# Kernel optimization log

Measured on AMD Instinct MI355X. Metric: run time of the kernel, lower is better.

The kernel has to match this reference:

```python
import math
import jax, jax.numpy as jnp
from jax import lax

D_MODEL = 4096
BATCH = 4
SEQ = 2048
DEPTH = 4
DEC_BATCH = 8
DEC_SEQ = 1
PAST_LEN = 8192
PAGE_SIZE = 128

N_A_LAYERS = DEPTH // 2
N_B_LAYERS = DEPTH - N_A_LAYERS
D_RNN = D_MODEL
LRU_BLOCKS = 16
LRU_BS = D_RNN // LRU_BLOCKS
CONV_W = 4
LRU_C = 8.0
N_HEADS = 32
HEAD_DIM = D_MODEL // N_HEADS
N_KV = 4
Q_PER_KV = N_HEADS // N_KV
CMP_BLK = 32
CMP_STRIDE = 16
CMP_HID = 2 * HEAD_DIM
SLC_BLK = 64
TOP_N = 16
WINDOW = 512
N_BUCKETS = 32
MAX_DIST = 128
GLOBAL_QBLK = 32
WIN_QBLK = 128
NEG = -1e30
BIG = 1e30
EPS = 1e-6


def rms_norm(x, g):
    xf = x.astype(jnp.float32)
    y = xf * lax.rsqrt(jnp.mean(xf * xf, axis=-1, keepdims=True) + EPS)
    return (y * g.astype(jnp.float32)).astype(x.dtype)


def rel_bucket(d):
    d = jnp.maximum(d, 0)
    n_exact = N_BUCKETS // 2
    df = jnp.maximum(d, 1).astype(jnp.float32)
    large = n_exact + (jnp.log(df / n_exact) / math.log(MAX_DIST / n_exact)
                       * (N_BUCKETS - n_exact)).astype(jnp.int32)
    large = jnp.minimum(large, N_BUCKETS - 1)
    return jnp.where(d < n_exact, d, large)


def rglru_layer(x, pos, h0, conv0, norm_g, w_in, conv_w, conv_b, w_rg, b_rg, w_ig, b_ig, lam, w_out):
    B, T, _ = x.shape
    u = rms_norm(x, norm_g) @ w_in
    xb, gate = u[..., :D_RNN], u[..., D_RNN:]
    xpad = jnp.concatenate([conv0.astype(xb.dtype), xb], axis=1)
    xc = conv_b
    for k in range(CONV_W):
        xc = xc + conv_w[k] * xpad[:, k:k + T]
    xblk = xc.reshape(B, T, LRU_BLOCKS, LRU_BS)
    r = jax.nn.sigmoid((jnp.einsum('btnd,nde->btne', xblk, w_rg).reshape(B, T, D_RNN) + b_rg).astype(jnp.float32))
    i = jax.nn.sigmoid((jnp.einsum('btnd,nde->btne', xblk, w_ig).reshape(B, T, D_RNN) + b_ig).astype(jnp.float32))
    log_a = -LRU_C * r * jax.nn.softplus(-lam.astype(jnp.float32))
    a = jnp.exp(log_a)
    mult = jnp.where((pos == 0)[None, :, None], 1.0, jnp.sqrt(-jnp.expm1(2.0 * log_a)))
    b_in = mult * i * xc.astype(jnp.float32)

    def step(h, ab):
        h = ab[0] * h + ab[1]
        return h, h

    h_last, hs = lax.scan(step, h0.astype(jnp.float32), (a.transpose(1, 0, 2), b_in.transpose(1, 0, 2)))
    hs = hs.transpose(1, 0, 2).astype(x.dtype)
    y = (hs * jax.nn.silu(gate)) @ w_out
    return x + y, h_last.astype(h0.dtype), xpad[:, T:].astype(conv0.dtype)


def shared_kv_rows(x, kv_norm, w_kv):
    B, T, _ = x.shape
    kv = (rms_norm(x, kv_norm) @ w_kv).reshape(B, T, 3, 2, N_KV, HEAD_DIM)
    return kv[:, :, 0], kv[:, :, 1], kv[:, :, 2]


def global_context(cmp_rows, slc_rows, k_norm, cmp_pos, w_cmp1, w_cmp2):
    L = cmp_rows.shape[1]
    n_cmp = (L - CMP_BLK) // CMP_STRIDE + 1
    n_slc = -(-L // SLC_BLK)
    idx = jnp.arange(n_cmp)[:, None] * CMP_STRIDE + jnp.arange(CMP_BLK)[None, :]
    blk = cmp_rows[:, idx] + cmp_pos.transpose(1, 0, 2)[None, None, :, :, None, :]
    hid = jax.nn.silu(jnp.einsum('bnlsgd,sldh->bsgnh', blk, w_cmp1))
    comp = jnp.einsum('bsgnh,shd->bsgnd', hid, w_cmp2)
    kc = rms_norm(comp[:, 0], k_norm[0])
    vc = comp[:, 1]

    def to_blocks(v):
        B = v.shape[0]
        v = jnp.pad(v, ((0, 0), (0, n_slc * SLC_BLK - L), (0, 0), (0, 0)))
        return v.reshape(B, n_slc, SLC_BLK, N_KV, HEAD_DIM).transpose(0, 3, 1, 2, 4)

    ks = to_blocks(rms_norm(slc_rows[:, :, 0], k_norm[1]))
    vs = to_blocks(slc_rows[:, :, 1])
    cs = jnp.arange(n_cmp)[:, None] * CMP_STRIDE
    ss = jnp.arange(n_slc)[None, :] * SLC_BLK
    ov = jnp.minimum(cs + CMP_BLK, ss + SLC_BLK) - jnp.maximum(cs, ss)
    m_imp = jnp.maximum(ov, 0).astype(jnp.float32) / CMP_BLK
    return kc, vc, ks, vs, m_imp


def nsa_global(q, q_pos, kc, vc, ks, vs, tbl, m_imp):
    B, G = q.shape[:2]
    n_cmp = kc.shape[2]
    n_slc = ks.shape[2]
    n_sel = min(TOP_N, n_slc)
    d_c = q_pos[:, None] - (jnp.arange(n_cmp) * CMP_STRIDE + (CMP_BLK - 1))[None, :]
    c_ok = d_c >= 0
    bias_c = tbl[:, rel_bucket(d_c)].transpose(0, 3, 1, 2)
    lc = jnp.einsum('bgrqd,bgnd->bgrqn', q, kc).astype(jnp.float32) + bias_c
    pc = jax.nn.softmax(jnp.where(c_ok, lc, NEG), axis=-1) * c_ok
    o_cmp = jnp.einsum('bgrqn,bgnd->bgrqd', pc.astype(vc.dtype), vc)
    imp = jnp.einsum('bgrqn,nj->bgqj', pc, m_imp)
    cur = q_pos // SLC_BLK
    j = jnp.arange(n_slc)[None, :]
    forced = (j == 0) | (j == cur[:, None]) | (j == cur[:, None] - 1)
    allowed = j <= cur[:, None]
    score = jnp.where(forced, BIG, jnp.where(allowed, imp, NEG))
    top_val, top_idx = lax.top_k(score, n_sel)
    blk_ok = top_val > 0.5 * NEG
    bi = jnp.arange(B)[:, None, None, None]
    gi = jnp.arange(G)[None, :, None, None]
    ksel = ks[bi, gi, top_idx]
    vsel = vs[bi, gi, top_idx]
    kpos = top_idx[..., None] * SLC_BLK + jnp.arange(SLC_BLK)
    d_s = q_pos[None, None, :, None, None] - kpos
    s_ok = blk_ok[..., None] & (d_s >= 0)
    bias_s = tbl[gi[..., None], rel_bucket(d_s)].transpose(0, 1, 5, 2, 3, 4)
    ls = jnp.einsum('bgrqd,bgqnkd->bgrqnk', q, ksel).astype(jnp.float32) + bias_s
    ls = jnp.where(s_ok[:, :, None], ls, NEG).reshape(B, G, q.shape[2], q.shape[3], n_sel * SLC_BLK)
    ps = jax.nn.softmax(ls, axis=-1).reshape(B, G, q.shape[2], q.shape[3], n_sel, SLC_BLK)
    o_slc = jnp.einsum('bgrqnk,bgqnkd->bgrqd', ps.astype(vsel.dtype), vsel)
    return o_cmp, o_slc


def window_attn(q, q_pos, kw, vw, k_pos, tbl):
    d = q_pos[:, None] - k_pos[None, :]
    ok = (d >= 0) & (d <= WINDOW) & (k_pos[None, :] >= 0)
    bias = tbl[:, rel_bucket(d)].transpose(0, 3, 1, 2)
    lw = jnp.einsum('bgrqd,bgkd->bgrqk', q, kw).astype(jnp.float32) + bias
    pw = jax.nn.softmax(jnp.where(ok, lw, NEG), axis=-1)
    return jnp.einsum('bgrqk,bgkd->bgrqd', pw.astype(vw.dtype), vw)


def prompt_attend(q, ctx, win_rows, k_norm, tbl):
    kc, vc, ks, vs, m_imp = ctx
    B, G, R, T, HD = q.shape
    pos = jnp.arange(T, dtype=jnp.int32)
    nq = T // GLOBAL_QBLK
    qg = q.reshape(B, G, R, nq, GLOBAL_QBLK, HD).transpose(3, 0, 1, 2, 4, 5)
    o_cmp, o_slc = lax.map(lambda a: nsa_global(a[0], a[1], kc, vc, ks, vs, tbl, m_imp),
                           (qg, pos.reshape(nq, GLOBAL_QBLK)))
    o_cmp = o_cmp.transpose(1, 2, 3, 0, 4, 5).reshape(B, G, R, T, HD)
    o_slc = o_slc.transpose(1, 2, 3, 0, 4, 5).reshape(B, G, R, T, HD)
    pad = ((0, 0), (0, 0), (WINDOW, 0), (0, 0))
    kw_pad = jnp.pad(rms_norm(win_rows[:, :, 0], k_norm[2]).transpose(0, 2, 1, 3), pad)
    vw_pad = jnp.pad(win_rows[:, :, 1].transpose(0, 2, 1, 3), pad)
    nw = T // WIN_QBLK
    qw = q.reshape(B, G, R, nw, WIN_QBLK, HD).transpose(3, 0, 1, 2, 4, 5)

    def win_block(a):
        qb, c = a
        start = c * WIN_QBLK
        kb = lax.dynamic_slice_in_dim(kw_pad, start, WINDOW + WIN_QBLK, axis=2)
        vb = lax.dynamic_slice_in_dim(vw_pad, start, WINDOW + WIN_QBLK, axis=2)
        k_pos = start - WINDOW + jnp.arange(WINDOW + WIN_QBLK, dtype=jnp.int32)
        q_pos = start + jnp.arange(WIN_QBLK, dtype=jnp.int32)
        return window_attn(qb, q_pos, kb, vb, k_pos, tbl)

    o_win = lax.map(win_block, (qw, jnp.arange(nw, dtype=jnp.int32)))
    o_win = o_win.transpose(1, 2, 3, 0, 4, 5).reshape(B, G, R, T, HD)
    return o_cmp, o_slc, o_win


def sample_attend(q, q_pos, ctx, full_win, win_pos, k_norm, tbl):
    kc, vc, ks, vs, m_imp = ctx
    o_cmp, o_slc = nsa_global(q, q_pos, kc, vc, ks, vs, tbl, m_imp)
    kw = rms_norm(full_win[:, :, 0], k_norm[2]).transpose(0, 2, 1, 3)
    vw = full_win[:, :, 1].transpose(0, 2, 1, 3)
    o_win = window_attn(q, q_pos, kw, vw, win_pos, tbl)
    return o_cmp, o_slc, o_win


def nsa_layer(x, attend, norm_g, w_in, gate_bias, q_norm, w_out):
    B, T, _ = x.shape
    HQ = N_HEADS * HEAD_DIM
    u = rms_norm(x, norm_g) @ w_in
    q = rms_norm(u[..., :HQ].reshape(B, T, N_KV, Q_PER_KV, HEAD_DIM), q_norm) * HEAD_DIM ** -0.5
    q = q.transpose(0, 2, 3, 1, 4)
    gate = u[..., HQ:2 * HQ]
    bg = jax.nn.sigmoid((u[..., 2 * HQ:] + gate_bias).astype(jnp.float32))
    bg = bg.reshape(B, T, N_KV, Q_PER_KV, 3).transpose(0, 2, 3, 1, 4)
    o_cmp, o_slc, o_win = attend(q)
    o = bg[..., 0:1] * o_cmp + bg[..., 1:2] * o_slc + bg[..., 2:3] * o_win
    o = o.transpose(0, 3, 1, 2, 4).reshape(B, T, HQ).astype(x.dtype)
    return x + (o * jax.nn.silu(gate)) @ w_out


def setup_inputs(seed: int = 0) -> dict:
    key = jax.random.key(seed)
    ks = jax.random.split(key, 32)
    f = jnp.float32
    n_pages = PAST_LEN // PAGE_SIZE
    n_used = DEC_BATCH * n_pages
    n_pool = (5 * n_used + 3) // 4
    wb = min(WINDOW, PAST_LEN)
    A, Bn = N_A_LAYERS, N_B_LAYERS

    def nrm(k, shape, scale):
        return jax.random.normal(k, shape, f) * scale

    a0 = jax.random.uniform(ks[16], (A, D_RNN), f, 0.9, 0.999)
    s = a0 ** (1.0 / LRU_C)
    return {
        "x_prompt": nrm(ks[0], (BATCH, SEQ, D_MODEL), 1.0),
        "x_sample": nrm(ks[1], (DEC_BATCH, DEC_SEQ, D_MODEL), 1.0),
        "cache_cmp_kv": nrm(ks[2], (n_pool, PAGE_SIZE, 2, N_KV, HEAD_DIM), 1.0),
# ... rest of the reference not shown
```

## Files before the change

### kernel.hip

```cpp
#include <hip/hip_runtime.h>
#include <cstdio>
#include <cstdint>

#define LAS __attribute__((address_space(3)))
#define GAS __attribute__((address_space(1)))
typedef unsigned short bf16_t;
typedef short bf16x8 __attribute__((ext_vector_type(8)));
typedef short s16x4 __attribute__((ext_vector_type(4)));
typedef float f32x4 __attribute__((ext_vector_type(4)));
typedef float f32x2 __attribute__((ext_vector_type(2)));
typedef float f32x16 __attribute__((ext_vector_type(16)));
typedef unsigned u32x4 __attribute__((ext_vector_type(4)));
typedef unsigned u32x2 __attribute__((ext_vector_type(2)));
#define DI __device__ __forceinline__

constexpr int DM = 4096, SEQ = 2048, NBATCH = 4, MP = NBATCH * SEQ  , NSMP = 8, PAST = 8192;
constexpr int NHEAD = 32, HD = 128, NKV = 4, RPG = 8, NIN = 8288  , NINP = 8448;
constexpr float EPS = 1e-6f, LOG2E = 1.4426950408889634f;
constexpr int NPHASE = 25;

constexpr size_t O_YP = 0, O_YS = O_YP + (size_t)MP * DM, O_PCMP = O_YS + (size_t)NSMP * DM, O_PSLC = O_PCMP + (size_t)MP * 1024,
    O_PWIN = O_PSLC + (size_t)MP * 1024, O_PLRU = O_PWIN + (size_t)NBATCH * 512 * 1024, O_PCONV = O_PLRU + 2 * NBATCH * DM,
    O_SCMP = O_PCONV + 2 * NBATCH * 3 * DM, O_SSLC = O_SCMP + NSMP * 1024, O_SWIN = O_SSLC + NSMP * 1024,
    O_SLRU = O_SWIN + (size_t)NSMP * 512 * 1024, O_SCONV = O_SLRU + 2 * NSMP * DM, O_END = O_SCONV + 2 * NSMP * 3 * DM;
// ... 35 lines not shown
constexpr int SM_POSB = SM_POSBP + 8192;
constexpr int SM_LUT = SM_POSB + 512;
constexpr int SM_XS = SM_LUT + 32 * 132;
constexpr int SM_XS16 = SM_XS + 2 * 32768;
constexpr int SM_US = SM_XS16 + 16384;
constexpr int SM_XCS16 = SM_US + 8 * 8448;
constexpr int SM_XCS = SM_XCS16 + 16384;
constexpr int SM_GS = SM_XCS + 32768;
constexpr int SM_HGS16 = SM_GS + 65536;
constexpr int SM_KVS = SM_HGS16 + 16384;
constexpr int SM_AOS16 = SM_KVS + 8 * 3072;
constexpr int SM_XS16B = SM_AOS16 + 16384;
constexpr int SM_ONES = SM_XS16B + 16384;
constexpr int SM_END = SM_ONES + 8192;
static_assert((size_t)SM_END * 4 <= 2 * MiB, "small region");
constexpr int CW_BAR = 4096, CW_QUEUE = 8192, CW_SPLIT = 12288;

constexpr int LDS_MAIN = 147712;
constexpr int LDS_MISC = LDS_MAIN;
constexpr int LDS_WTAB = LDS_MAIN + 256;
constexpr int LDS_BYTES = LDS_MAIN + 512;

DI int hw_wave_key() { return (int)__builtin_amdgcn_s_getreg((5 << 11) | 4); }
DI int tid_now(LAS unsigned char* lds) { const int wv = __builtin_amdgcn_readfirstlane(((volatile LAS int*)(lds + LDS_WTAB))[hw_wave_key()]); int l;
    asm volatile("v_mbcnt_lo_u32_b32 %0, -1, 0\n\tv_mbcnt_hi_u32_b32 %0, -1, %0" : "=v"(l)); return wv * 64 + l; }
DI int tid_now_st(volatile LAS unsigned* st) { return tid_now((LAS unsigned char*)(st - 8) - LDS_MISC); }
DI float bf2f(unsigned v) { return __uint_as_float(v << 16); }
DI unsigned cvt_pk_bf16(float lo, float hi) { unsigned r; asm volatile("v_cvt_pk_bf16_f32 %0, %1, %2" : "=v"(r) : "v"(lo), "v"(hi)); return r; }
DI float lo_bf(unsigned w) { return __uint_as_float(w << 16); }
DI float hi_bf(unsigned w) { return __uint_as_float(w & 0xffff0000u); }
DI float frcp(float x) { return __builtin_amdgcn_rcpf(x); }
// ... 64 lines not shown
            const unsigned tg = og / nx;
            if (og + 1u == (tg + 1u) * nx) xb_add(&bar[XB_TOPGEN], 1u);
            else XB_SPIN(xb_ld(&bar[XB_TOPGEN]) == tg, bar);
            __builtin_amdgcn_fence(__ATOMIC_ACQUIRE, "agent");
            xb_add(&bar[XB_XGEN(b.x)], 1u);
            asm volatile("s_waitcnt vmcnt(0)" ::: "memory");
        } else {
            XB_SPIN(xb_ld(&bar[XB_XGEN(b.x)]) == gen, bar);
            __builtin_amdgcn_fence(__ATOMIC_ACQUIRE, "agent");
            asm volatile("s_waitcnt vmcnt(0)" ::: "memory");
        }
    }
    __syncthreads();
}

__device__ __forceinline__ void split_arrive(unsigned* ctr, volatile LAS unsigned* st) {
    asm volatile("s_waitcnt vmcnt(0)" ::: "memory");
    __syncthreads();
    if (tid_now_st(st) == 0) { __builtin_amdgcn_fence(__ATOMIC_RELEASE, "agent"); asm volatile("s_waitcnt vmcnt(0)" ::: "memory"); (void)xb_add(ctr, 1u); }
}
__device__ __forceinline__ void split_wait(unsigned* ctr, unsigned target, volatile LAS unsigned* st) {
    if (tid_now_st(st) == 0) { while (xb_ld(ctr) < target) __builtin_amdgcn_s_sleep(1); }
    __syncthreads();
    __builtin_amdgcn_fence(__ATOMIC_ACQUIRE, "agent");
}

namespace pg8 {
constexpr int BM = 256, BK = 64, HALF = 128, HTB = HALF * BK * 2, STAGE_BYTES = 8 * HTB, NXCD = 8, WGM = 8;
__host__ __device__ __forceinline__ int lds_byte(int r, int c) { const int st = (r >> 4) * 2 + (c >> 5), rr = r & 15, cc = c & 31, ob = rr * 64 + cc * 2; return st * 1024 + (ob ^ (((ob >> 9) & 1) << 5)); }
__host__ __device__ __forceinline__ void stage_rc(int b, int& R, int& C) { const int st = b / 1024, sb = b % 1024, swz = sb ^ (((sb >> 9) & 1) << 5); R = (st >> 1) * 16 + swz / 64; C = (st & 1) * 32 + (swz % 64) / 2; }
__host__ __device__ __forceinline__ int perm32(int rho) { const int n = rho >> 4, i = rho & 15; return 8 * (i >> 2) + 4 * n + (i & 3); }

struct Unit { int pm, pn, ks; };
struct Gemm { const bf16_t* A; const bf16_t* Bt; int lda, ldb, K, ablk;
    unsigned* wctr = nullptr; unsigned wtarget = 0; volatile LAS unsigned* wst = nullptr;
    DI const char* a_ptr(const Unit& u) const { return (const char*)(A + (size_t)u.pm * BM * lda + (size_t)u.ks * K + (ablk ? (u.pn >> 1) * 256 : 0)); }
    DI const char* b_ptr(const Unit& u) const { return (const char*)(Bt + (size_t)u.pn * BM * ldb + (size_t)u.ks * K); }
};
struct StaticOrder {
    int nM, nN, nwg, G, c;
    DI void init(int M, int N, int G_, int c_) { nM = M / BM; nN = N / BM; nwg = nM * nN; G = G_; c = c_; }
    DI bool next(int i, Unit& u) const {
        const long L = (long)i * G + c; if (L >= nwg) return false;
        int wgid = (int)L; { const int q = nwg / NXCD, r = nwg % NXCD, xcd = wgid % NXCD, off = wgid / NXCD; wgid = (xcd < r ? xcd * (q + 1) : r * (q + 1) + (xcd - r) * q) + off; }
        const int nig = WGM * nN, gid = wgid / nig, fm = gid * WGM, gsz = (nM - fm) < WGM ? (nM - fm) : WGM;
        u.pm = fm + ((wgid % nig) % gsz); u.pn = (wgid % nig) / gsz; u.ks = 0; return true;
    }
};
struct ListOrder {
    int total, G, c, kshift, kmask, mode;
    DI bool next(int i, Unit& u) const {
        const int L = i * G + c; if (c < 0 || L >= total) return false;
        u.pm = L >> kshift; u.ks = L & kmask; u.pn = mode == 0 ? (u.pm >> 6) : mode == 1 ? (u.pm >> 3) : 32; return true;
    }
};

template <class Epi, class Sched>
__device__ __forceinline__ void gemm_phase(LAS unsigned char* lds, const Gemm g, const Sched& S, const Epi& E) {
    int tid = tid_now(lds); asm volatile("" : "+v"(tid));
    const int wid = __builtin_amdgcn_readfirstlane(tid >> 6), lane = tid & 63, wr = wid >> 2, wc = wid & 3, fr = lane & 15, fq = lane >> 4;
    const int K = g.K, nt = K / BK;
    unsigned voffA, voffB;
// ... 40 lines not shown
        for (int t = 0; t < nt; t += 2) {
            const bool last = (t == nt - 2);
            const char* a1 = cA + (size_t)(t + 1) * kstep;
            const char* a2 = last ? nA : cA + (size_t)(t + 2) * kstep; const char* b2 = last ? nB : cB + (size_t)(t + 2) * kstep;
            const char* a3 = a2 + kstep; const char* b3 = b2 + kstep;
            PG8_LDB(B0, 0, 0); PG8_LDB(B1, 0, 1); PG8_SCHED; PG8_LDA(At, 0, 0); PG8_STAGE(PG8_SA(1, 1), a1 + hstepA, voffA);
            PG8_WAIT_V(8); PG8_WAIT_L(0); PG8_BAR; PG8_MMA(0, 0, At, B0); PG8_MMA(0, 1, At, B1); PG8_BAR; PG8_SCHED;
            PG8_LDA(At, 0, 1); PG8_STAGE(PG8_SB(0, 0), b2, voffB); PG8_STAGE(PG8_SB(0, 1), b2 + hstepB, voffB); PG8_STAGE(PG8_SA(0, 0), a2, voffA);
            PG8_WAIT_V(8); PG8_WAIT_L(0); PG8_BAR; PG8_MMA(1, 0, At, B0); PG8_MMA(1, 1, At, B1); PG8_BAR; PG8_SCHED;
            PG8_LDB(B0, 1, 0); PG8_LDB(B1, 1, 1); PG8_SCHED; PG8_LDA(At, 1, 0); PG8_STAGE(PG8_SA(0, 1), a2 + hstepA, voffA);
            PG8_WAIT_V(8); PG8_WAIT_L(0); PG8_BAR; PG8_MMA(0, 0, At, B0); PG8_MMA(0, 1, At, B1); PG8_BAR; PG8_SCHED;
            PG8_LDA(At, 1, 1); PG8_STAGE(PG8_SB(1, 0), b3, voffB); PG8_STAGE(PG8_SB(1, 1), b3 + hstepB, voffB); PG8_STAGE(PG8_SA(1, 0), a3, voffA);
            PG8_WAIT_V(8); PG8_WAIT_L(0); PG8_BAR; PG8_MMA(1, 0, At, B0); PG8_MMA(1, 1, At, B1); PG8_BAR; PG8_SCHED;
        }
        if (wr == 0) PG8_BAR;
        if (g.wctr && ui == 0) split_wait(g.wctr, g.wtarget, g.wst);
        E(acc, cur, wr, wc, fr, fq);
        if (!has_next) break;
#pragma unroll
        for (int a = 0; a < 2; ++a)
#pragma unroll
            for (int b = 0; b < 2; ++b)
#pragma unroll
                for (int m = 0; m < 4; ++m)
#pragma unroll
                    for (int n = 0; n < 2; ++n) acc[a][b][m][n] = (f32x4){0.f, 0.f, 0.f, 0.f};
        cur = nxt; cA = nA; cB = nB; ++ui;
        if (wr == 1) PG8_BAR;
    }
    PG8_WAIT_V(0);
    PG8_BAR;
// ... 74 lines not shown
            f32x4 nx[4];
            if (rg < 7) { const size_t offn = (size_t)(row0 + ((rg + 1) >> 2) * HALF + ((rg + 1) & 3) * 16) * ldc + col0;
#pragma unroll
                for (int q = 0; q < 4; ++q) nx[q] = *(const f32x4*)(base + offn + (q >> 1) * HALF + (q & 1) * 16); }
#pragma unroll
            for (int q = 0; q < 4; ++q) *(f32x4*)(out + off + (q >> 1) * HALF + (q & 1) * 16) = cur[q] + acc[ai][q >> 1][m][q & 1];
            if (rg < 7) {
#pragma unroll
                for (int q = 0; q < 4; ++q) cur[q] = nx[q]; }
            asm volatile("" ::: "memory"); }
    }
};
template <bool F32OUT>
struct EpiXRes {
    static constexpr bool PERM = true;
    bf16_t* X; float* OF; float* part;
    DI void operator()(EPI_ARGS) const {
        const int row0 = u.pm * BM + wr * 64 + fr, col0 = u.pn * BM + wc * 32 + 8 * fq;
        u32x4 cur[2]; float ssv[8];
        { const size_t off = (size_t)row0 * DM + col0; cur[0] = *(const u32x4*)(X + off); cur[1] = *(const u32x4*)(X + off + HALF); }
#pragma unroll
        for (int rg = 0; rg < 8; ++rg) { const int ai = rg >> 2, m = rg & 3; const size_t off = (size_t)(row0 + ai * HALF + m * 16) * DM + col0;
            u32x4 nx[2];
            if (rg < 7) { const size_t offn = (size_t)(row0 + ((rg + 1) >> 2) * HALF + ((rg + 1) & 3) * 16) * DM + col0;
                nx[0] = *(const u32x4*)(X + offn); nx[1] = *(const u32x4*)(X + offn + HALF); }
            float ss = 0.f;
#pragma unroll
            for (int bj = 0; bj < 2; ++bj) { float v[8]; unpack8(cur[bj], v);
#pragma unroll
                for (int e = 0; e < 8; ++e) v[e] += acc[ai][bj][m][e >> 2][e & 3];
                if (F32OUT) { *(f32x4*)(OF + off + bj * HALF) = (f32x4){v[0], v[1], v[2], v[3]}; *(f32x4*)(OF + off + bj * HALF + 4) = (f32x4){v[4], v[5], v[6], v[7]}; }
                else {
#pragma unroll
                    for (int e = 0; e < 8; ++e) ss += v[e] * v[e];
                    *(u32x4*)(X + off + bj * HALF) = pack8f(v); } }
            ssv[rg] = ss;
            if (rg < 7) { cur[0] = nx[0]; cur[1] = nx[1]; }
            asm volatile("" ::: "memory"); }
        if (!F32OUT) {
#pragma unroll
            for (int rg = 0; rg < 8; ++rg) { float t = ssv[rg]; t += shx<16>(t); t = half_sum(t); ssv[rg] = t; }
            if (fq == 0) { float* pp = part + (size_t)(u.pn * 4 + wc) * MP + row0;
#pragma unroll
                for (int rg = 0; rg < 8; ++rg) pp[(rg >> 2) * HALF + (rg & 3) * 16] = ssv[rg]; } }
    }
};
// ... 469 lines not shown
        if (C.tid < 128 * NSUB) { const int sb = C.tid >> 7, idx = C.tid & 127, row = idx >> 4, col = idx & 15, g2 = gp * NSUB + sb;
            if (g2 < ngroups) { const int l2 = (row >> 2) * 16 + col, v = row & 3; float s = 0.f;
#pragma unroll
                for (int q = 0; q < KS; ++q) s += red[(sb * KS + q) * 256 + l2 * 4 + v];
                outf(row, g2 * 16 + col, s); } }
        __syncthreads();
    }
}

struct TrDesc { const float* W; const float* gain; bf16_t* dst; int ldw, k0, n0, nvalid, ldk, drow0; };
DI void tr_load(const TrDesc& d, int lane, float (&v)[64]) {
    if (lane < d.nvalid) { const float* wp = d.W + (size_t)d.k0 * d.ldw + d.n0 + lane;
#pragma unroll
        for (int i = 0; i < 64; ++i) v[i] = __builtin_nontemporal_load(wp + (size_t)i * d.ldw); }
}
DI void tr_store(const TrDesc& d, int lane, float (&v)[64]) {
    if (lane < d.nvalid) {
        if (d.gain) {
#pragma unroll
            for (int i = 0; i < 64; ++i) v[i] *= d.gain[d.k0 + i]; }
        bf16_t* dp = d.dst + (size_t)(d.drow0 + lane) * d.ldk + d.k0;
#pragma unroll
        for (int i = 0; i < 8; ++i) *(u32x4*)(dp + i * 8) = pack8f(v + i * 8); }
}
DI void norm_row(const float* x, bf16_t* xb, float* rs, int lane, const bf16_t* y = nullptr, float* xnew = nullptr) {
    f32x4 v[16]; float ss = 0.f;
#pragma unroll
    for (int j = 0; j < 16; ++j) v[j] = *(const f32x4*)(x + j * 256 + lane * 4);
    if (y) {
        u32x2 yw[16];
#pragma unroll
        for (int j = 0; j < 16; ++j) yw[j] = *(const u32x2*)(y + j * 256 + lane * 4);
#pragma unroll
        for (int j = 0; j < 16; ++j) { v[j][0] += lo_bf(yw[j].x); v[j][1] += hi_bf(yw[j].x); v[j][2] += lo_bf(yw[j].y); v[j][3] += hi_bf(yw[j].y); *(f32x4*)(xnew + j * 256 + lane * 4) = v[j]; } }
#pragma unroll
    for (int j = 0; j < 16; ++j) ss += v[j][0] * v[j][0] + v[j][1] * v[j][1] + v[j][2] * v[j][2] + v[j][3] * v[j][3];
    ss = wave_sum(ss);
    if (lane == 0) *rs = frsq(ss * (1.f / DM) + EPS);
// ... 10 lines not shown
        d.dst = (bf16_t*)(ws + WS_WGT) + (size_t)L * 8192 * 256; d.drow0 = (blk * 2 + ((nt * 64) >> 7)) * 256 + gi * 128 + ((nt * 64) & 127); }
    else if (r < T_WKV) { r -= T_W2T; const int L = r >> 12, q = r & 4095; kt = q >> 6; nt = q & 63; d.W = C.in[17] + (size_t)L * DM * DM; d.ldw = DM; d.dst = (bf16_t*)(ws + WS_W2T) + (size_t)L * DM * DM; d.drow0 = nt * 64; }
    else if (r < T_WIN) { r -= T_WKV; kt = r / 48; nt = r % 48; d.W = C.in[19]; d.ldw = 3072; d.gain = C.in[18]; d.dst = (bf16_t*)(ws + WS_WKVT); d.drow0 = nt * 64; }
    else if (r < T_WOUT) { r -= T_WIN; const int L = r / 8320, q = r % 8320; kt = q / 130; nt = q % 130; d.W = C.in[26] + (size_t)L * DM * NIN; d.ldw = NIN; d.nvalid = nt == 129 ? 32 : 64; d.gain = C.in[25] + L * DM; d.dst = (bf16_t*)(ws + WS_WINT) + (size_t)L * NINP * DM; d.drow0 = nt * 64; }
    else if (r < T_WC1) { r -= T_WOUT; const int L = r >> 12, q = r & 4095; kt = q >> 6; nt = q & 63; d.W = C.in[29] + (size_t)L * DM * DM; d.ldw = DM; d.dst = (bf16_t*)(ws + WS_WOUTT) + (size_t)L * DM * DM; d.drow0 = nt * 64; }
    else if (r < T_WC2) { r -= T_WC1; const int s = r >> 8, q = r & 255; kt = q >> 2; nt = q & 3; d.W = C.in[22] + (size_t)s * DM * 256; d.ldw = 256; d.dst = (bf16_t*)(ws + WS_WC1T) + (size_t)s * 256 * DM; d.drow0 = nt * 64; }
    else { r -= T_WC2; const int s = r >> 3, q = r & 7; kt = q >> 1; nt = q & 1; d.W = C.in[23] + (size_t)s * 256 * 128; d.ldw = 128; d.ldk = 256; d.dst = (bf16_t*)(ws + WS_WC2T) + (size_t)s * 128 * 256; d.drow0 = nt * 64; }
    d.k0 = kt * 64; d.n0 = nt * 64;
}
DI void convert_tasks(const Ctx& C, int lo0, int hi0, int lo1 = 0, int hi1 = 0, int lo2 = 0, int hi2 = 0, int lo3 = 0, int hi3 = 0) {
    const int gw = C.vcu * 8 + C.wave, NGW = C.G * 8, lane = C.lane; unsigned char* ws = C.ws;
#pragma unroll 1
    for (int k = 0; k < 4; ++k) { const int lo = k == 0 ? lo0 : k == 1 ? lo1 : k == 2 ? lo2 : lo3, hi = k == 0 ? hi0 : k == 1 ? hi1 : k == 2 ? hi2 : hi3;
    if (lo < T_CACHE) {
#pragma unroll 1
        for (int it = lo + gw; it < hi; it += NGW) { float va[64]; TrDesc da; tr_decode(C, it, da); tr_load(da, lane, va); tr_store(da, lane, va); }
        continue; }
#pragma unroll 1
    for (int it = lo + gw; it < hi; it += NGW) {
        int r = it;
        if (r < T_NORM) {
            r -= T_CACHE; const int* ptab = (const int*)C.in[7]; bf16_t* dst = (bf16_t*)(ws + WS_CMPS);
            f32x4 v[2][4]; int bb[2], pp[2];
#pragma unroll
            for (int rr = 0; rr < 2; ++rr) { const int row = r * 2 + rr, b = row >> 13, pos = row & 8191; bb[rr] = b; pp[rr] = pos;
                const float* src = C.in[2] + ((size_t)ptab[b * 64 + (pos >> 7)] * 128 + (pos & 127)) * 1024;
#pragma unroll
                for (int j = 0; j < 4; ++j) v[rr][j] = __builtin_nontemporal_load((const f32x4*)(src + j * 256 + lane * 4)); }
#pragma unroll
            for (int rr = 0; rr < 2; ++rr)
#pragma unroll
// ... 6 lines not shown
        if (r < T_LUT) { r -= T_POSB; const int kc = r >> 3, s = (r >> 2) & 1, hq = r & 3, h = hq * 64 + lane; float acc = 0.f; const float* pos = C.in[21] + (size_t)s * DM; const float* w1 = C.in[22] + (size_t)s * DM * 256;
#pragma unroll 1
            for (int k = kc * 256; k < kc * 256 + 256; k += 16) { const float* wp = w1 + (size_t)k * 256 + h; float wv[16];
#pragma unroll
                for (int u = 0; u < 16; ++u) wv[u] = wp[u * 256];
                __builtin_amdgcn_sched_barrier(0);
#pragma unroll
                for (int u = 0; u < 16; ++u) acc += pos[k + u] * wv[u];
                __builtin_amdgcn_sched_barrier(0); }
            C.sm[SM_POSBP + (kc * 2 + s) * 256 + h] = acc; continue; }
        if (r < T_PAD) { r -= T_LUT; const int idx = r * 64 + lane; const int head = idx / 132, i = idx % 132; C.sm[SM_LUT + idx] = C.in[24][rel_bucket_dev(i < 128 ? i : 128) * 32 + head] * LOG2E; continue; }
        { r -= T_PAD; const int L = r / 160, row = NIN + r % 160; bf16_t* dp = (bf16_t*)(ws + WS_WINT) + ((size_t)L * NINP + row) * DM + lane * 64; const u32x4 z = {0u, 0u, 0u, 0u};
#pragma unroll
          for (int i = 0; i < 8; ++i) *(u32x4*)(dp + i * 8) = z; }
    } }
}
DI void conv_phase(const Ctx& C, int L) {
    const bf16_t* U = (const bf16_t*)(C.ws + WS_U); bf16_t* XC = (bf16_t*)(C.ws + WS_XC);
    const float* cw = C.in[10] + (size_t)L * 4 * DM; const float* cb = C.in[11] + (size_t)L * DM;
    const int c0 = C.tid * 8;
    float w[4][8], bia[8];
#pragma unroll
    for (int k = 0; k < 4; ++k) { const f32x4 a = *(const f32x4*)(cw + k * DM + c0), b = *(const f32x4*)(cw + k * DM + c0 + 4);
#pragma unroll
        for (int e = 0; e < 4; ++e) { w[k][e] = a[e]; w[k][4 + e] = b[e]; } }
    { const f32x4 a = *(const f32x4*)(cb + c0), b = *(const f32x4*)(cb + c0 + 4);
#pragma unroll
      for (int e = 0; e < 4; ++e) { bia[e] = a[e]; bia[4 + e] = b[e]; } }
    for (int u = C.vcu; u < 256; u += C.G) {
        const int b = u >> 6, t0 = (u & 63) * 32; const size_t r0 = (size_t)b * SEQ + t0;
// ... 18 lines not shown
            for (int e = 0; e < 8; ++e) { pc[e] = x0[e]; pc[DM + e] = x1[e]; pc[2 * DM + e] = x2[e]; } }
    }
}
template <int PASS>
DI void scan_phase(const Ctx& C, int L) {
    const bf16_t* LA = (const bf16_t*)(C.ws + WS_LA); const bf16_t* BIN = (const bf16_t*)(C.ws + WS_BIN); const bf16_t* U = (const bf16_t*)(C.ws + WS_U);
    bf16_t* HG = (bf16_t*)(C.ws + WS_HG); float* AGA = (float*)(C.ws + WS_AGG); float* AGH = AGA + 4 * 16 * DM;
    for (int u = C.vcu; u < 256; u += C.G) {
        const int b = u >> 6, ch = (u >> 2) & 15, slab = u & 3, c0 = slab * 1024 + C.tid * 2; const size_t r0 = (size_t)b * SEQ + ch * 128;
        float h0 = 0.f, h1 = 0.f, s0 = 0.f, s1 = 0.f;
        if (PASS == 3) { for (int j = 0; j < ch; ++j) { const f32x2 a = *(const f32x2*)(AGA + (size_t)(b * 16 + j) * DM + c0), hh = *(const f32x2*)(AGH + (size_t)(b * 16 + j) * DM + c0); h0 = a[0] * h0 + hh[0]; h1 = a[1] * h1 + hh[1]; } }
#pragma unroll 1
        for (int tb = 0; tb < 128; tb += 16) {
            unsigned lw[16], bw[16], gw[16];
#pragma unroll
            for (int i = 0; i < 16; ++i) { lw[i] = *(const unsigned*)(LA + (r0 + tb + i) * DM + c0); bw[i] = *(const unsigned*)(BIN + (r0 + tb + i) * DM + c0);
                if (PASS == 3) gw[i] = *(const unsigned*)(U + (r0 + tb + i) * 8192 + DM + c0); }
#pragma unroll
            for (int i = 0; i < 16; ++i) { const float l0 = lo_bf(lw[i]), l1 = hi_bf(lw[i]);
                h0 = __builtin_amdgcn_exp2f(l0 * LOG2E) * h0 + lo_bf(bw[i]); h1 = __builtin_amdgcn_exp2f(l1 * LOG2E) * h1 + hi_bf(bw[i]);
                if (PASS == 1) { s0 += l0; s1 += l1; }
                else { *(unsigned*)(HG + (r0 + tb + i) * DM + c0) = cvt_pk_bf16(h0 * siluf_(lo_bf(gw[i])), h1 * siluf_(hi_bf(gw[i]))); } }
        }
        if (PASS == 1) { *(f32x2*)(AGA + (size_t)(b * 16 + ch) * DM + c0) = (f32x2){__expf(s0), __expf(s1)}; *(f32x2*)(AGH + (size_t)(b * 16 + ch) * DM + c0) = (f32x2){h0, h1}; }
        else if (ch == 15) { *(f32x2*)(C.out + O_PLRU + (size_t)(L * NBATCH + b) * DM + c0) = (f32x2){h0, h1}; }
    }
}
DI void rs_phase(const Ctx& C, const float* part, const float* xs) {
    LAS float* red = (LAS float*)C.lds;
    const int rl = C.tid & 31, q = C.tid >> 5;
    for (int r0 = C.vcu * 32; r0 < MP; r0 += C.G * 32) {
        const float* pp = part + (size_t)(q * 4) * MP + r0 + rl;
// ... 258 lines not shown
#define XA ((float*)(ws + WS_XA))
#define XBF ((float*)(ws + WS_XBF))
#define XSA (sm + SM_XS)
#define XSB (sm + SM_XS + 32768)

    if (IN(0) && EN(0)) { convert_tasks(reopaque(C), T_W1T, T_W1T + 8192, T_NORM, T_POSB, T_LUT, T_PAD); } SEAM(0);

#pragma unroll 1
    for (int L = 0; L < 2; ++L) {
        const int pb = 1 + 7 * L;
        { size_t z_ = 0; asm volatile("" : "+s"(z_)); ws += z_; sm = (float*)((unsigned char*)sm + z_); rs = (const float*)((const unsigned char*)rs + z_); }
        int bid = blockIdx.x; asm volatile("" : "+s"(bid));
        const float* xsin = L == 0 ? C.in[1] : XSA; float* xsout = L == 0 ? XSA : XSB;
        if (IN(pb + 0) && EN(1)) {
            pg8::Gemm g{XB16, (const bf16_t*)(ws + WS_W1T) + (size_t)L * 8192 * DM, DM, DM, DM, 0}; pg8::StaticOrder S; S.init(MP, 8192, C.G, bid);
            if (L == 1) { g.wctr = (unsigned*)(ws + WS_CTL) + CW_SPLIT; g.wtarget = (unsigned)C.G; g.wst = MISC + 8; }
            pg8::EpiBf16Rs E{(bf16_t*)(ws + WS_U), (bf16_t*)(ws + WS_U), 8192, rs, 1 << 20};
            const bool cf = bid & 1;
            if (cf) { if (L == 0) convert_tasks(reopaque(C), T_WGT, T_WGT + 512, T_W2T, T_W2T + 4096, T_W1T + 8192, T_W1T + 16384, T_POSB, T_LUT); else convert_tasks(reopaque(C), T_CACHE, T_NORM); }
            pg8::gemm_phase(C.lds, g, S, E);
            if (!cf) { if (L == 0) convert_tasks(reopaque(C), T_WGT, T_WGT + 512, T_W2T, T_W2T + 4096, T_W1T + 8192, T_W1T + 16384, T_POSB, T_LUT); else convert_tasks(reopaque(C), T_CACHE, T_NORM); }
            float* us = sm + SM_US; const float* rss = rs + MP;
            skinny_gemm(reopaque(C), XS16, DM, (const bf16_t*)(ws + WS_W1T) + (size_t)L * 8192 * DM, DM, 8192, DM, 0, [=](int row, int col, float v) { us[row * 8448 + col] = v * rss[row]; });
        } SEAM(pb + 0);
        if (IN(pb + 1) && EN(2)) {
            if (L == 0 && bid == 0) { float s_ = 0.f; int t_ = tid_now(C.lds); asm volatile("" : "+v"(t_));
                float pv_[16];
#pragma unroll
                for (int kc = 0; kc < 16; ++kc) pv_[kc] = sm[SM_POSBP + kc * 512 + t_];
                __builtin_amdgcn_sched_barrier(0);
#pragma unroll
                for (int kc = 0; kc < 16; ++kc) s_ += pv_[kc];
                sm[SM_POSB + t_] = s_; }
            conv_phase(reopaque(C), L); sample_conv(reopaque(C), L); } SEAM(pb + 1);
        if (IN(pb + 2) && EN(3)) {
            pg8::Gemm g{(const bf16_t*)(ws + WS_XC), (const bf16_t*)(ws + WS_WGT) + (size_t)L * 8192 * 256, DM, 256, 256, 1}; pg8::StaticOrder S; S.init(MP, 8192, C.G, bid);
// ... 1 lines not shown
            pg8::gemm_phase(C.lds, g, S, E);
            float* gs = sm + SM_GS;
            skinny_gemm(reopaque(C), (const bf16_t*)(sm + SM_XCS16), DM, (const bf16_t*)(ws + WS_WGT) + (size_t)L * 8192 * 256, 256, 8192, 256, 1, [=](int row, int col, float v) { gs[row * 8192 + col] = v; });
        } SEAM(pb + 2);
        if (IN(pb + 3) && EN(4)) { scan_phase<1>(reopaque(C), L); sample_scan(reopaque(C), L); } SEAM(pb + 3);
        if (IN(pb + 4) && EN(5)) { scan_phase<3>(reopaque(C), L); } SEAM(pb + 4);
        if (IN(pb + 5) && EN(6)) {
            pg8::Gemm g{(const bf16_t*)(ws + WS_HG), (const bf16_t*)(ws + WS_W2T) + (size_t)L * DM * DM, DM, DM, DM, 0}; pg8::StaticOrder S; S.init(MP, DM, C.G, bid);
            pg8::EpiXRes<false> E{XB16, nullptr, (float*)(ws + WS_YB)};
            const bool cf = bid & 1;
            if (cf) { if (L == 0) convert_tasks(reopaque(C), T_WGT + 512, T_WGT + 1024, T_W2T + 4096, T_W2T + 8192, T_WKV, T_WIN, T_WC1, T_CACHE); else convert_tasks(reopaque(C), T_WIN, T_WIN + 8320, T_PAD, T_END); }
            pg8::gemm_phase(C.lds, g, S, E);
            if (!cf) { if (L == 0) convert_tasks(reopaque(C), T_WGT + 512, T_WGT + 1024, T_W2T + 4096, T_W2T + 8192, T_WKV, T_WIN, T_WC1, T_CACHE); else convert_tasks(reopaque(C), T_WIN, T_WIN + 8320, T_PAD, T_END); }
            skinny_gemm<1>(reopaque(C), (const bf16_t*)(sm + SM_HGS16), DM, (const bf16_t*)(ws + WS_W2T) + (size_t)L * DM * DM, DM, DM, DM, 0, [=](int row, int col, float v) { xsout[row * DM + col] = xsin[row * DM + col] + v; });
        } SEAM(pb + 5);
        if (IN(pb + 6) && EN(7)) { rs_phase(reopaque(C), (const float*)(ws + WS_YB), xsout); split_arrive((unsigned*)(ws + WS_CTL) + CW_SPLIT + L * 16, MISC + 8); }
    }

    if (IN(15) && EN(8)) {
        { pg8::Gemm g{XB16, (const bf16_t*)(ws + WS_WKVT), DM, DM, DM, 0}; pg8::StaticOrder S; S.init(MP, 3072, C.G, bid);
          g.wctr = (unsigned*)(ws + WS_CTL) + CW_SPLIT + 16; g.wtarget = (unsigned)C.G; g.wst = MISC + 8;
          pg8::EpiKV E{C.out + O_PCMP, C.out + O_PSLC, (float*)(ws + WS_WINRAW), rs};
          const bool cf = blockIdx.x & 1;
          if (cf) convert_tasks(reopaque(C), T_WOUT, T_WOUT + 4096);
          pg8::gemm_phase(C.lds, g, S, E);
          if (!cf) convert_tasks(reopaque(C), T_WOUT, T_WOUT + 4096); }
        { pg8::Gemm g{(const bf16_t*)(ws + WS_CMPS), (const bf16_t*)(ws + WS_WC1T), 2048, DM, DM, 0}; pg8::ListOrder S{128, C.G, (bid + C.G / 2) % C.G, 0, 0, 0};
          pg8::EpiHidS E{(bf16_t*)(ws + WS_HIDS), sm + SM_POSB};
          pg8::gemm_phase(C.lds, g, S, E); }
        float* kvs = sm + SM_KVS; const float* rss = rs + MP;
        skinny_gemm<1>(reopaque(C), XS16, DM, (const bf16_t*)(ws + WS_WKVT), DM, 3072, DM, 0, [=](int row, int col, float v) { kvs[row * 3072 + col] = v * rss[row]; });
    } SEAM(15);
    if (IN(16) && EN(9)) { kvpost_phase(reopaque(C)); } SEAM(16);

#pragma unroll 1
    for (int li = 0; li < 2; ++li) {
        { size_t z_ = 0; asm volatile("" : "+s"(z_)); ws += z_; sm = (float*)((unsigned char*)sm + z_); rs = (const float*)((const unsigned char*)rs + z_); }
        int bid = blockIdx.x; asm volatile("" : "+s"(bid));
        const int pb = li == 0 ? 17 : 22, p_att = li == 0 ? 19 : 23, p_out = li == 0 ? 20 : 24;
        const float* xsin = li == 0 ? XSB : XSA; float* xsout = li == 0 ? XSA : C.out + O_YS;
        const bf16_t* WIN = (const bf16_t*)(ws + WS_WINT) + (size_t)li * NINP * DM;
        if (IN(pb) && EN(10)) {
            { pg8::Gemm g{XB16, WIN, DM, DM, DM, 0}; pg8::StaticOrder S; S.init(MP, 8192, C.G, bid);
              if (li == 1) { g.wctr = (unsigned*)(ws + WS_CTL) + CW_SPLIT + 2 * 16; g.wtarget = (unsigned)C.G; g.wst = MISC + 8; }
              pg8::EpiBf16Rs E{(bf16_t*)(ws + WS_U), (bf16_t*)(ws + WS_U) + (size_t)MP * DM, DM, rs, 16};
              const bool cf = bid & 1;
              if (cf && li == 0) convert_tasks(reopaque(C), T_WIN + 8320, T_WIN + 16640);
              pg8::gemm_phase(C.lds, g, S, E);
              if (!cf && li == 0) convert_tasks(reopaque(C), T_WIN + 8320, T_WIN + 16640); }
            { pg8::Gemm g{XB16, WIN, DM, DM, 512, 0}; pg8::ListOrder S{256, C.G, bid, 3, 7, 2};
              pg8::EpiPart E{(float*)(ws + WS_BIN), (size_t)MP * 128, 128, 1};
              pg8::gemm_phase(C.lds, g, S, E); }
            if (li == 0) { pg8::Gemm g{(const bf16_t*)(ws + WS_CMPP), (const bf16_t*)(ws + WS_WC1T), 2048, DM, 512, 0}; pg8::ListOrder S{128, C.G, bid, 3, 7, 1};
              pg8::EpiPart E{(float*)(ws + WS_LA), (size_t)4096 * 256, 256, 0};
              pg8::gemm_phase(C.lds, g, S, E); }
            float* us = sm + SM_US; const float* rss = rs + MP;
            skinny_gemm(reopaque(C), XS16, DM, WIN, DM, 8192, DM, 0, [=](int row, int col, float v) { us[row * 8448 + col] = v * rss[row]; });
            skinny_gemm<1>(reopaque(C), XS16, DM, WIN + (size_t)8192 * DM, DM, NIN - 8192, DM, 0, [=](int row, int col, float v) { us[row * 8448 + 8192 + col] = v * rss[row]; });
        } SEAM(pb);
// ... 10 lines not shown
#pragma unroll 1
            for (;;) {
                const int idx = (int)MISC[16];
                if (idx >= 32 + 1024) break;
                if (idx < 32) { satt::unit(reopaque(C), S, idx >> 2, idx & 3, sm + SM_US, C.in[28] + li * HD, C.in[27] + li * 96, sm + SM_LUT, (bf16_t*)(sm + SM_AOS16));
                    if (tid_now(C.lds) == 0) MISC[16] = __hip_atomic_fetch_add(qctr, 1u, __ATOMIC_RELAXED, __HIP_MEMORY_SCOPE_AGENT);
                    __syncthreads(); }
                else { const int i = idx - 32, qt = 63 - (i >> 4), bg = i & 15; att::attn_unit(C.lds, T, bg >> 2, bg & 3, qt, qctr, MISC + 16); }
            }
        } SEAM(p_att);
        if (IN(p_out) && EN(13)) {
            pg8::Gemm g{(const bf16_t*)(ws + WS_XC), (const bf16_t*)(ws + WS_WOUTT) + (size_t)li * DM * DM, DM, DM, DM, 0}; pg8::StaticOrder S; S.init(MP, DM, C.G, bid);
            const bool cf = bid & 1;
            if (cf && li == 0) convert_tasks(reopaque(C), T_WOUT + 4096, T_WOUT + 8192);
            if (li == 0) { pg8::EpiXRes<false> E{XB16, nullptr, (float*)(ws + WS_YB)}; pg8::gemm_phase(C.lds, g, S, E); }
            else { pg8::EpiXRes<true> E{XB16, C.out + O_YP, nullptr}; pg8::gemm_phase(C.lds, g, S, E); }
            if (!cf && li == 0) convert_tasks(reopaque(C), T_WOUT + 4096, T_WOUT + 8192);
            skinny_gemm<1>(reopaque(C), (const bf16_t*)(sm + SM_AOS16), DM, (const bf16_t*)(ws + WS_WOUTT) + (size_t)li * DM * DM, DM, DM, DM, 0, [=](int row, int col, float v) { xsout[row * DM + col] = xsin[row * DM + col] + v; });
        } SEAM(p_out);
        if (li == 0) { if (IN(21) && EN(14)) { rs_phase(reopaque(C), (const float*)(ws + WS_YB), xsout); split_arrive((unsigned*)(ws + WS_CTL) + CW_SPLIT + 2 * 16, MISC + 8); } }
    }
#undef IN
#undef SEAM
#undef XB16
#undef XS16
#undef XA
#undef XBF
#undef XSA
#undef XSB
}

#ifndef N_LAUNCH_MODE
#define N_LAUNCH_MODE 1
#endif
extern "C" void kernel_launch(void* const* d_in, const int* in_sizes, int n_in, void* d_out, int out_size, void* d_ws, size_t ws_size, hipStream_t stream) {
// ... 28 lines not shown
```

Baseline: 4.633 ms.

## Replace split counters with seams, stage stores through LDS, reorder GEMM/convert work

Removes the split_arrive/split_wait counter handshake that let the next GEMM start before rs_phase finished, and ends those phases with full grid seams instead. It also routes the fp32 residual epilogue stores and the weight-transpose stores through a swizzled LDS patch so global writes are row-contiguous. Convert tasks now run in the middle of the first GEMM, after each block's first few tiles, instead of before or after all of them. Pass-3 scan loads become nontemporal. The full seams give up the overlap the counters allowed, and the LDS staging adds shared-memory traffic plus an extra __syncthreads.

```diff
diff --git a/kernel.hip b/kernel.hip
--- a/kernel.hip
+++ b/kernel.hip
@@ -73,7 +73,7 @@
 constexpr int SM_ONES = SM_XS16B + 16384;
 constexpr int SM_END = SM_ONES + 8192;
 static_assert((size_t)SM_END * 4 <= 2 * MiB, "small region");
-constexpr int CW_BAR = 4096, CW_QUEUE = 8192, CW_SPLIT = 12288;
+constexpr int CW_BAR = 4096, CW_QUEUE = 8192;
 
 constexpr int LDS_MAIN = 147712;
 constexpr int LDS_MISC = LDS_MAIN;
@@ -168,17 +168,6 @@
     __syncthreads();
 }
 
-__device__ __forceinline__ void split_arrive(unsigned* ctr, volatile LAS unsigned* st) {
-    asm volatile("s_waitcnt vmcnt(0)" ::: "memory");
-    __syncthreads();
-    if (tid_now_st(st) == 0) { __builtin_amdgcn_fence(__ATOMIC_RELEASE, "agent"); asm volatile("s_waitcnt vmcnt(0)" ::: "memory"); (void)xb_add(ctr, 1u); }
-}
-__device__ __forceinline__ void split_wait(unsigned* ctr, unsigned target, volatile LAS unsigned* st) {
-    if (tid_now_st(st) == 0) { while (xb_ld(ctr) < target) __builtin_amdgcn_s_sleep(1); }
-    __syncthreads();
-    __builtin_amdgcn_fence(__ATOMIC_ACQUIRE, "agent");
-}
-
 namespace pg8 {
 constexpr int BM = 256, BK = 64, HALF = 128, HTB = HALF * BK * 2, STAGE_BYTES = 8 * HTB, NXCD = 8, WGM = 8;
 __host__ __device__ __forceinline__ int lds_byte(int r, int c) { const int st = (r >> 4) * 2 + (c >> 5), rr = r & 15, cc = c & 31, ob = rr * 64 + cc * 2; return st * 1024 + (ob ^ (((ob >> 9) & 1) << 5)); }
@@ -187,7 +176,6 @@
 
 struct Unit { int pm, pn, ks; };
 struct Gemm { const bf16_t* A; const bf16_t* Bt; int lda, ldb, K, ablk;
-    unsigned* wctr = nullptr; unsigned wtarget = 0; volatile LAS unsigned* wst = nullptr;
     DI const char* a_ptr(const Unit& u) const { return (const char*)(A + (size_t)u.pm * BM * lda + (size_t)u.ks * K + (ablk ? (u.pn >> 1) * 256 : 0)); }
     DI const char* b_ptr(const Unit& u) const { return (const char*)(Bt + (size_t)u.pn * BM * ldb + (size_t)u.ks * K); }
 };
@@ -200,6 +188,10 @@
         const int nig = WGM * nN, gid = wgid / nig, fm = gid * WGM, gsz = (nM - fm) < WGM ? (nM - fm) : WGM;
         u.pm = fm + ((wgid % nig) % gsz); u.pn = (wgid % nig) / gsz; u.ks = 0; return true;
     }
+};
+struct RangeOrder {
+    StaticOrder S; int lo, hi;
+    DI bool next(int i, Unit& u) const { const int k = lo + i; if (k >= hi) return false; return S.next(k, u); }
 };
 struct ListOrder {
     int total, G, c, kshift, kmask, mode;
@@ -270,7 +262,6 @@
             PG8_WAIT_V(8); PG8_WAIT_L(0); PG8_BAR; PG8_MMA(1, 0, At, B0); PG8_MMA(1, 1, At, B1); PG8_BAR; PG8_SCHED;
         }
         if (wr == 0) PG8_BAR;
-        if (g.wctr && ui == 0) split_wait(g.wctr, g.wtarget, g.wst);
         E(acc, cur, wr, wc, fr, fq);
         if (!has_next) break;
 #pragma unroll
@@ -375,7 +366,7 @@
 template <bool F32OUT>
 struct EpiXRes {
     static constexpr bool PERM = true;
-    bf16_t* X; float* OF; float* part;
+    bf16_t* X; float* OF; float* part; LAS unsigned char* patch = nullptr;
     DI void operator()(EPI_ARGS) const {
         const int row0 = u.pm * BM + wr * 64 + fr, col0 = u.pn * BM + wc * 32 + 8 * fq;
         u32x4 cur[2]; float ssv[8];
@@ -390,7 +381,13 @@
             for (int bj = 0; bj < 2; ++bj) { float v[8]; unpack8(cur[bj], v);
 #pragma unroll
                 for (int e = 0; e < 8; ++e) v[e] += acc[ai][bj][m][e >> 2][e & 3];
-                if (F32OUT) { *(f32x4*)(OF + off + bj * HALF) = (f32x4){v[0], v[1], v[2], v[3]}; *(f32x4*)(OF + off + bj * HALF + 4) = (f32x4){v[4], v[5], v[6], v[7]}; }
+                if (F32OUT) {
+                    LAS unsigned char* pt = patch + (wr * 4 + wc) * 2048;
+                    *(LAS f32x4*)(pt + fr * 128 + (((fq * 2) ^ (fr & 7)) << 4)) = (f32x4){v[0], v[1], v[2], v[3]};
+                    *(LAS f32x4*)(pt + fr * 128 + (((fq * 2 + 1) ^ (fr & 7)) << 4)) = (f32x4){v[4], v[5], v[6], v[7]};
+                    const int ln = fq * 16 + fr, c = ln & 7; float* ob = OF + (size_t)(u.pm * BM + wr * 64 + ai * HALF + m * 16) * DM + u.pn * BM + bj * HALF + wc * 32 + c * 4;
+#pragma unroll
+                    for (int j = 0; j < 2; ++j) { const int row = j * 8 + (ln >> 3); *(f32x4*)(ob + (size_t)row * DM) = *(LAS const f32x4*)(pt + row * 128 + ((c ^ (row & 7)) << 4)); } }
                 else {
 #pragma unroll
                     for (int e = 0; e < 8; ++e) ss += v[e] * v[e];
@@ -890,14 +887,18 @@
 #pragma unroll
         for (int i = 0; i < 64; ++i) v[i] = __builtin_nontemporal_load(wp + (size_t)i * d.ldw); }
 }
-DI void tr_store(const TrDesc& d, int lane, float (&v)[64]) {
+DI void tr_store(const TrDesc& d, int lane, float (&v)[64], LAS unsigned char* patch) {
     if (lane < d.nvalid) {
         if (d.gain) {
 #pragma unroll
             for (int i = 0; i < 64; ++i) v[i] *= d.gain[d.k0 + i]; }
-        bf16_t* dp = d.dst + (size_t)(d.drow0 + lane) * d.ldk + d.k0;
-#pragma unroll
-        for (int i = 0; i < 8; ++i) *(u32x4*)(dp + i * 8) = pack8f(v + i * 8); }
+#pragma unroll
+        for (int i = 0; i < 8; ++i) *(LAS u32x4*)(patch + lane * 128 + ((i ^ (lane & 7)) << 4)) = pack8f(v + i * 8); }
+    const int rr = lane >> 3, c = lane & 7;
+#pragma unroll
+    for (int j = 0; j < 8; ++j) { const int row = j * 8 + rr;
+        if (row < d.nvalid) { const u32x4 w = *(LAS const u32x4*)(patch + row * 128 + ((c ^ (row & 7)) << 4));
+            *(u32x4*)(d.dst + (size_t)(d.drow0 + row) * d.ldk + d.k0 + c * 8) = w; } }
 }
 DI void norm_row(const float* x, bf16_t* xb, float* rs, int lane, const bf16_t* y = nullptr, float* xnew = nullptr) {
     f32x4 v[16]; float ss = 0.f;
@@ -938,7 +939,7 @@
     for (int k = 0; k < 4; ++k) { const int lo = k == 0 ? lo0 : k == 1 ? lo1 : k == 2 ? lo2 : lo3, hi = k == 0 ? hi0 : k == 1 ? hi1 : k == 2 ? hi2 : hi3;
     if (lo < T_CACHE) {
 #pragma unroll 1
-        for (int it = lo + gw; it < hi; it += NGW) { float va[64]; TrDesc da; tr_decode(C, it, da); tr_load(da, lane, va); tr_store(da, lane, va); }
+        for (int it = lo + gw; it < hi; it += NGW) { float va[64]; TrDesc da; tr_decode(C, it, da); tr_load(da, lane, va); tr_store(da, lane, va, C.lds + C.wave * 8192); }
         continue; }
 #pragma unroll 1
     for (int it = lo + gw; it < hi; it += NGW) {
@@ -975,6 +976,7 @@
 #pragma unroll
           for (int i = 0; i < 8; ++i) *(u32x4*)(dp + i * 8) = z; }
     } }
+    __syncthreads();
 }
 DI void conv_phase(const Ctx& C, int L) {
     const bf16_t* U = (const bf16_t*)(C.ws + WS_U); bf16_t* XC = (bf16_t*)(C.ws + WS_XC);
@@ -1023,8 +1025,10 @@
         for (int tb = 0; tb < 128; tb += 16) {
             unsigned lw[16], bw[16], gw[16];
 #pragma unroll
-            for (int i = 0; i < 16; ++i) { lw[i] = *(const unsigned*)(LA + (r0 + tb + i) * DM + c0); bw[i] = *(const unsigned*)(BIN + (r0 + tb + i) * DM + c0);
-                if (PASS == 3) gw[i] = *(const unsigned*)(U + (r0 + tb + i) * 8192 + DM + c0); }
+            for (int i = 0; i < 16; ++i) {
+                if (PASS == 3) { lw[i] = __builtin_nontemporal_load((const unsigned*)(LA + (r0 + tb + i) * DM + c0)); bw[i] = __builtin_nontemporal_load((const unsigned*)(BIN + (r0 + tb + i) * DM + c0));
+                    gw[i] = __builtin_nontemporal_load((const unsigned*)(U + (r0 + tb + i) * 8192 + DM + c0)); }
+                else { lw[i] = *(const unsigned*)(LA + (r0 + tb + i) * DM + c0); bw[i] = *(const unsigned*)(BIN + (r0 + tb + i) * DM + c0); } }
 #pragma unroll
             for (int i = 0; i < 16; ++i) { const float l0 = lo_bf(lw[i]), l1 = hi_bf(lw[i]);
                 h0 = __builtin_amdgcn_exp2f(l0 * LOG2E) * h0 + lo_bf(bw[i]); h1 = __builtin_amdgcn_exp2f(l1 * LOG2E) * h1 + hi_bf(bw[i]);
@@ -1313,12 +1317,11 @@
         const float* xsin = L == 0 ? C.in[1] : XSA; float* xsout = L == 0 ? XSA : XSB;
         if (IN(pb + 0) && EN(1)) {
             pg8::Gemm g{XB16, (const bf16_t*)(ws + WS_W1T) + (size_t)L * 8192 * DM, DM, DM, DM, 0}; pg8::StaticOrder S; S.init(MP, 8192, C.G, bid);
-            if (L == 1) { g.wctr = (unsigned*)(ws + WS_CTL) + CW_SPLIT; g.wtarget = (unsigned)C.G; g.wst = MISC + 8; }
             pg8::EpiBf16Rs E{(bf16_t*)(ws + WS_U), (bf16_t*)(ws + WS_U), 8192, rs, 1 << 20};
-            const bool cf = bid & 1;
-            if (cf) { if (L == 0) convert_tasks(reopaque(C), T_WGT, T_WGT + 512, T_W2T, T_W2T + 4096, T_W1T + 8192, T_W1T + 16384, T_POSB, T_LUT); else convert_tasks(reopaque(C), T_CACHE, T_NORM); }
-            pg8::gemm_phase(C.lds, g, S, E);
-            if (!cf) { if (L == 0) convert_tasks(reopaque(C), T_WGT, T_WGT + 512, T_W2T, T_W2T + 4096, T_W1T + 8192, T_W1T + 16384, T_POSB, T_LUT); else convert_tasks(reopaque(C), T_CACHE, T_NORM); }
+            const int slot = (bid & 7) >> 1;
+            { pg8::RangeOrder R{S, 0, slot}; pg8::gemm_phase(C.lds, g, R, E); }
+            if (L == 0) convert_tasks(reopaque(C), T_WGT, T_WGT + 512, T_W2T, T_W2T + 4096, T_W1T + 8192, T_W1T + 16384, T_POSB, T_LUT); else convert_tasks(reopaque(C), T_CACHE, T_NORM);
+            { pg8::RangeOrder R{S, slot, 1 << 20}; pg8::gemm_phase(C.lds, g, R, E); }
             float* us = sm + SM_US; const float* rss = rs + MP;
             skinny_gemm(reopaque(C), XS16, DM, (const bf16_t*)(ws + WS_W1T) + (size_t)L * 8192 * DM, DM, 8192, DM, 0, [=](int row, int col, float v) { us[row * 8448 + col] = v * rss[row]; });
         } SEAM(pb + 0);
@@ -1350,12 +1353,11 @@
             if (!cf) { if (L == 0) convert_tasks(reopaque(C), T_WGT + 512, T_WGT + 1024, T_W2T + 4096, T_W2T + 8192, T_WKV, T_WIN, T_WC1, T_CACHE); else convert_tasks(reopaque(C), T_WIN, T_WIN + 8320, T_PAD, T_END); }
             skinny_gemm<1>(reopaque(C), (const bf16_t*)(sm + SM_HGS16), DM, (const bf16_t*)(ws + WS_W2T) + (size_t)L * DM * DM, DM, DM, DM, 0, [=](int row, int col, float v) { xsout[row * DM + col] = xsin[row * DM + col] + v; });
         } SEAM(pb + 5);
-        if (IN(pb + 6) && EN(7)) { rs_phase(reopaque(C), (const float*)(ws + WS_YB), xsout); split_arrive((unsigned*)(ws + WS_CTL) + CW_SPLIT + L * 16, MISC + 8); }
+        if (IN(pb + 6) && EN(7)) { rs_phase(reopaque(C), (const float*)(ws + WS_YB), xsout); } SEAM(pb + 6);
     }
 
     if (IN(15) && EN(8)) {
         { pg8::Gemm g{XB16, (const bf16_t*)(ws + WS_WKVT), DM, DM, DM, 0}; pg8::StaticOrder S; S.init(MP, 3072, C.G, bid);
-          g.wctr = (unsigned*)(ws + WS_CTL) + CW_SPLIT + 16; g.wtarget = (unsigned)C.G; g.wst = MISC + 8;
           pg8::EpiKV E{C.out + O_PCMP, C.out + O_PSLC, (float*)(ws + WS_WINRAW), rs};
           const bool cf = blockIdx.x & 1;
           if (cf) convert_tasks(reopaque(C), T_WOUT, T_WOUT + 4096);
@@ -1378,7 +1380,6 @@
         const bf16_t* WIN = (const bf16_t*)(ws + WS_WINT) + (size_t)li * NINP * DM;
         if (IN(pb) && EN(10)) {
             { pg8::Gemm g{XB16, WIN, DM, DM, DM, 0}; pg8::StaticOrder S; S.init(MP, 8192, C.G, bid);
-              if (li == 1) { g.wctr = (unsigned*)(ws + WS_CTL) + CW_SPLIT + 2 * 16; g.wtarget = (unsigned)C.G; g.wst = MISC + 8; }
               pg8::EpiBf16Rs E{(bf16_t*)(ws + WS_U), (bf16_t*)(ws + WS_U) + (size_t)MP * DM, DM, rs, 16};
               const bool cf = bid & 1;
               if (cf && li == 0) convert_tasks(reopaque(C), T_WIN + 8320, T_WIN + 16640);
@@ -1419,11 +1420,11 @@
             const bool cf = bid & 1;
             if (cf && li == 0) convert_tasks(reopaque(C), T_WOUT + 4096, T_WOUT + 8192);
             if (li == 0) { pg8::EpiXRes<false> E{XB16, nullptr, (float*)(ws + WS_YB)}; pg8::gemm_phase(C.lds, g, S, E); }
-            else { pg8::EpiXRes<true> E{XB16, C.out + O_YP, nullptr}; pg8::gemm_phase(C.lds, g, S, E); }
+            else { pg8::EpiXRes<true> E{XB16, C.out + O_YP, nullptr, C.lds + 131072}; pg8::gemm_phase(C.lds, g, S, E); }
             if (!cf && li == 0) convert_tasks(reopaque(C), T_WOUT + 4096, T_WOUT + 8192);
             skinny_gemm<1>(reopaque(C), (const bf16_t*)(sm + SM_AOS16), DM, (const bf16_t*)(ws + WS_WOUTT) + (size_t)li * DM * DM, DM, DM, DM, 0, [=](int row, int col, float v) { xsout[row * DM + col] = xsin[row * DM + col] + v; });
         } SEAM(p_out);
-        if (li == 0) { if (IN(21) && EN(14)) { rs_phase(reopaque(C), (const float*)(ws + WS_YB), xsout); split_arrive((unsigned*)(ws + WS_CTL) + CW_SPLIT + 2 * 16, MISC + 8); } }
+        if (li == 0) { if (IN(21) && EN(14)) { rs_phase(reopaque(C), (const float*)(ws + WS_YB), xsout); } SEAM(21); }
     }
 #undef IN
 #undef SEAM
```

Result: faster. 4.450 ms, median of 2 (-4.0%).
